# Kernel optimization log

Hardware: AMD Instinct MI355X
Metric: run time of the kernel (lower is better)

## Reference

```python
import math
import jax, jax.numpy as jnp
from jax import lax
import numpy as np

D_MODEL = 1024
BATCH = 2
SEQ = 8192
DEPTH = 1
DEC_BATCH = 128
DEC_SEQ = 4
PAST_LEN = 2048
PAGE_SIZE = 128

H_M = 4
DH_M = 128
W_M = H_M * DH_M
CHUNK = 64
F_BIAS_LO = 3.0
F_BIAS_HI = 6.0
H_D = 4
DQK_D = 64
DV_D = 2 * DQK_D
W_D = H_D * DV_D
Q_BLOCK = 128
D_FF = 2816
CONV_W = 3
EPS = 1e-6
IN_SIZES = (W_M, W_M, W_M, W_M, 2 * H_M, H_D * 2 * DQK_D, H_D * 2 * DQK_D, W_D, D_MODEL, D_MODEL)
D_IN = 4 * W_M + 2 * H_M + 2 * H_D * 2 * DQK_D + W_D + 2 * D_MODEL


def rms_norm(x, g):
    xf = x.astype(jnp.float32)
    y = xf * lax.rsqrt(jnp.mean(xf * xf, axis=-1, keepdims=True) + EPS)
    return (y * g.astype(jnp.float32)).astype(x.dtype)


def adaln_terms(c, w_ada, b_ada):
    ada = jnp.einsum('bd,de->be', c, w_ada) + b_ada
    return jnp.split(ada[:, None, :], 6, axis=-1)


def split_columns(z):
    offsets = np.cumsum(np.array(IN_SIZES))[:-1].tolist()
    return jnp.split(z, offsets, axis=-1)


def chunk_len(t):
    return CHUNK if t % CHUNK == 0 else t


def mlstm_scan(q, k, v, i_raw, logf, C0, n0, m0):
    B, T, H, Dh = q.shape
    L = chunk_len(T)
    nc = T // L

    def to_chunks(a):
        return jnp.moveaxis(a.reshape((B, nc, L) + a.shape[2:]), 1, 0)

    causal = jnp.tril(jnp.ones((L, L), dtype=bool))[None, :, :, None]

    def step(carry, blk):
        C, n, m = carry
        qb, kb, vb, ib, fb = blk
        F = jnp.cumsum(fb, axis=1)
        a = ib - F
        m_t = F + jnp.maximum(m[:, None, :], lax.cummax(a, axis=1))
        logD = jnp.where(causal, F[:, :, None, :] + a[:, None, :, :] - m_t[:, :, None, :], -jnp.inf)
        s = jnp.einsum('bthd,bshd->btsh', qb, kb) * jnp.exp(logD)
        inter = jnp.exp(F + m[:, None, :] - m_t)
        num = jnp.einsum('btsh,bshv->bthv', s, vb) + inter[..., None] * jnp.einsum('bhvd,bthd->bthv', C, qb)
        den = jnp.sum(s, axis=2) + inter * jnp.einsum('bhd,bthd->bth', n, qb)
        h = num / jnp.maximum(jnp.abs(den), jnp.exp(-m_t))[..., None]
        m_end = m_t[:, -1]
        F_end = F[:, -1]
        w_end = jnp.exp(F_end[:, None, :] + a - m_end[:, None, :])
        decay = jnp.exp(F_end + m - m_end)
        C_new = decay[..., None, None] * C + jnp.einsum('bsh,bshv,bshd->bhvd', w_end, vb, kb)
        n_new = decay[..., None] * n + jnp.einsum('bsh,bshd->bhd', w_end, kb)
        return (C_new, n_new, m_end), h

    blocks = (to_chunks(q), to_chunks(k), to_chunks(v), to_chunks(i_raw), to_chunks(logf))
    (C, n, m), hs = lax.scan(step, (C0, n0, m0), blocks)
    return jnp.moveaxis(hs, 0, 1).reshape(B, T, H, Dh), C, n, m


def mlstm_branch(mq, mk, mv, mo, mif, b_if, g_norm, C0, n0, m0):
    B, T, _ = mq.shape
    f32 = jnp.float32
    q = mq.astype(f32).reshape(B, T, H_M, DH_M)
    k = mk.astype(f32).reshape(B, T, H_M, DH_M) * (DH_M ** -0.5)
    v = mv.astype(f32).reshape(B, T, H_M, DH_M)
    gates = mif.astype(f32) + b_if.astype(f32)
    i_raw = gates[..., :H_M]
    logf = jax.nn.log_sigmoid(gates[..., H_M:])
    h, C, n, m = mlstm_scan(q, k, v, i_raw, logf, C0.astype(f32), n0.astype(f32), m0.astype(f32))
    h = rms_norm(h, g_norm.reshape(H_M, DH_M)).astype(mq.dtype)
    out = jax.nn.sigmoid(mo) * h.reshape(B, T, W_M)
    return out, C, n, m


def diff_attend(q1, q2, k1, k2, v, mask, lam):
    scale = DQK_D ** -0.5
    s1 = jnp.einsum('bqhd,bkhd->bhqk', q1, k1).astype(jnp.float32) * scale
    s2 = jnp.einsum('bqhd,bkhd->bhqk', q2, k2).astype(jnp.float32) * scale
    s1 = jnp.where(mask, s1, -jnp.inf)
    s2 = jnp.where(mask, s2, -jnp.inf)
    a = jax.nn.softmax(s1, axis=-1) - lam * jax.nn.softmax(s2, axis=-1)
    return jnp.einsum('bhqk,bkhv->bqhv', a.astype(v.dtype), v)


def diff_branch(dq, dk, dv, lq1, lk1, lq2, lk2, g_norm, lam_init, past_k, past_v):
    B, T, _ = dq.shape
    f32 = jnp.float32
    q = dq.reshape(B, T, H_D, 2 * DQK_D)
    k_rows = dk.reshape(B, T, H_D, 2 * DQK_D)
    v_rows = dv.reshape(B, T, H_D, DV_D)
    lam = (jnp.exp(jnp.sum(lq1.astype(f32) * lk1.astype(f32)))
           - jnp.exp(jnp.sum(lq2.astype(f32) * lk2.astype(f32))) + lam_init)
    q1, q2 = q[..., :DQK_D], q[..., DQK_D:]
    if past_k is None:
        k1, k2 = k_rows[..., :DQK_D], k_rows[..., DQK_D:]
        nb = T // Q_BLOCK
        key_pos = jnp.arange(T)

        def block(args):
            bi, qb1, qb2 = args
            q_pos = bi * Q_BLOCK + jnp.arange(Q_BLOCK)
            return diff_attend(qb1, qb2, k1, k2, v_rows, key_pos[None, :] <= q_pos[:, None], lam)

        def to_blocks(a):
            return jnp.moveaxis(a.reshape(B, nb, Q_BLOCK, H_D, DQK_D), 1, 0)

        o = lax.map(block, (jnp.arange(nb), to_blocks(q1), to_blocks(q2)))
        o = jnp.moveaxis(o, 0, 1).reshape(B, T, H_D, DV_D)
    else:
        past_len = past_k.shape[1]
        k_all = jnp.concatenate([past_k.astype(k_rows.dtype), k_rows], axis=1)
        v_all = jnp.concatenate([past_v.astype(v_rows.dtype), v_rows], axis=1)
        mask = jnp.arange(past_len + T)[None, :] <= past_len + jnp.arange(T)[:, None]
        o = diff_attend(q1, q2, k_all[..., :DQK_D], k_all[..., DQK_D:], v_all, mask, lam)
    o = rms_norm(o, g_norm.reshape(H_D, DV_D)) * (1.0 - lam_init)
    return o.reshape(B, T, W_D), k_rows, v_rows


def conv_ffn(h, w_up, conv_w, conv_b, w_down, conv_state):
    T = h.shape[1]
    u = jnp.einsum('btd,df->btf', h, w_up)
    a, b = u[..., :D_FF], u[..., D_FF:]
    a_ext = jnp.concatenate([conv_state.astype(a.dtype), a], axis=1)
    conv = conv_b
    for j in range(CONV_W):
        conv = conv + conv_w[j] * a_ext[:, j:j + T]
    out = jnp.einsum('btf,fd->btd', jax.nn.gelu(conv, approximate=True) * b, w_down)
    return out, a_ext[:, -(CONV_W - 1):]


def layer_forward(x, c, p, lam_init, past_k, past_v, C0, n0, m0, conv0):
    shift1, scale1, gate1, shift2, scale2, gate2 = adaln_terms(c, p['w_ada'], p['b_ada'])
    h = rms_norm(x, p['g_pre_mix']) * (1.0 + scale1) + shift1
    z = jnp.einsum('btd,de->bte', h, p['w_in'])
    mq, mk, mv, mo, mif, dq, dk, dv, gm, gd = split_columns(z)
    hm, C, n, m = mlstm_branch(mq, mk, mv, mo, mif, p['b_if'], p['g_mlstm'], C0, n0, m0)
    hd, k_rows, v_rows = diff_branch(dq, dk, dv, p['lq1'], p['lk1'], p['lq2'], p['lk2'],
                                     p['g_diff'], lam_init, past_k, past_v)
    merged = (jax.nn.sigmoid(gm) * jnp.einsum('btw,wd->btd', hm, p['w_proj_m'])
              + jax.nn.sigmoid(gd) * jnp.einsum('btw,wd->btd', hd, p['w_proj_d']))
    y = jnp.einsum('btd,de->bte', merged, p['w_out'])
    x = x + gate1 * rms_norm(y, p['g_post_mix'])
    h2 = rms_norm(x, p['g_pre_ffn']) * (1.0 + scale2) + shift2
    f, conv_new = conv_ffn(h2, p['w_up'], p['conv_w'], p['conv_b'], p['w_down'], conv0)
    x = x + gate2 * rms_norm(f, p['g_post_ffn'])
    return x, k_rows, v_rows, C, n, m, conv_new


def setup_inputs(seed: int = 0) -> dict:
    key = jax.random.key(seed)
    ks = jax.random.split(key, 40)
    n_pages = PAST_LEN // PAGE_SIZE
    n_used = DEC_BATCH * n_pages
    n_pool = (n_used * 5) // 4

    def nrm(k, shape, scale=1.0):
        return scale * jax.random.normal(k, shape, jnp.float32)

    def gain(k, shape):
        return 1.0 + 0.05 * jax.random.normal(k, shape, jnp.float32)

    page_table = jax.random.permutation(ks[6], n_pool)[:n_used].reshape(DEC_BATCH, n_pages).astype(jnp.int32)
    f_bias = jnp.broadcast_to(jnp.linspace(F_BIAS_LO, F_BIAS_HI, H_M, dtype=jnp.float32), (DEPTH, H_M))
    b_if = jnp.concatenate([nrm(ks[16], (DEPTH, H_M), 0.1), f_bias + nrm(ks[17], (DEPTH, H_M), 0.1)], axis=-1)
    return {
        'x_prompt': nrm(ks[0], (BATCH, SEQ, D_MODEL)),
        'x_sample': nrm(ks[1], (DEC_BATCH, DEC_SEQ, D_MODEL)),
        'c_prompt': nrm(ks[2], (BATCH, D_MODEL)),
        'c_sample': nrm(ks[3], (DEC_BATCH, D_MODEL)),
        'cache_k': nrm(ks[4], (DEPTH, n_pool, PAGE_SIZE, H_D, 2 * DQK_D)),
        'cache_v': nrm(ks[5], (DEPTH, n_pool, PAGE_SIZE, H_D, DV_D)),
        'page_table': page_table,
        'state_C': nrm(ks[7], (DEPTH, DEC_BATCH, H_M, DH_M, DH_M), 0.1),
        'state_n': nrm(ks[8], (DEPTH, DEC_BATCH, H_M, DH_M), 0.1),
        'state_m': jax.random.uniform(ks[9], (DEPTH, DEC_BATCH, H_M), jnp.float32, 0.0, 4.0),
        'state_conv': nrm(ks[10], (DEPTH, DEC_BATCH, CONV_W - 1, D_FF)),
        'w_ada': nrm(ks[11], (DEPTH, D_MODEL, 6 * D_MODEL), 0.5 * D_MODEL ** -0.5),
        'b_ada': nrm(ks[12], (DEPTH, 6 * D_MODEL), 0.01),
        'g_pre_mix': gain(ks[13], (DEPTH, D_MODEL)),
        'g_post_mix': gain(ks[14], (DEPTH, D_MODEL)),
        'w_in': nrm(ks[15], (DEPTH, D_MODEL, D_IN), D_MODEL ** -0.5),
        'b_if': b_if,
        'g_mlstm': gain(ks[18], (DEPTH, W_M)),
        'lambda_q1': nrm(ks[19], (DEPTH, DQK_D), 0.1),
        'lambda_k1': nrm(ks[20], (DEPTH, DQK_D), 0.1),
        'lambda_q2': nrm(ks[21], (DEPTH, DQK_D), 0.1),
        'lambda_k2': nrm(ks[22], (DEPTH, DQK_D), 0.1),
        'g_diff': gain(ks[23], (DEPTH, W_D)),
        'w_proj_m': nrm(ks[24], (DEPTH, W_M, D_MODEL), W_M ** -0.5),
        'w_proj_d': nrm(ks[25], (DEPTH, W_D, D_MODEL), W_D ** -0.5),
        'w_out': nrm(ks[26], (DEPTH, D_MODEL, D_MODEL), D_MODEL ** -0.5),
        'g_pre_ffn': gain(ks[27], (DEPTH, D_MODEL)),
        'g_post_ffn': gain(ks[28], (DEPTH, D_MODEL)),
        'w_up': nrm(ks[29], (DEPTH, D_MODEL, 2 * D_FF), D_MODEL ** -0.5),
        'conv_w': nrm(ks[30], (DEPTH, CONV_W, D_FF), CONV_W ** -0.5),
        'conv_b': nrm(ks[31], (DEPTH, D_FF), 0.01),
        'w_down': nrm(ks[32], (DEPTH, D_FF, D_MODEL), D_FF ** -0.5),
    }


def reference(x_prompt, x_sample, c_prompt, c_sample, cache_k, cache_v, page_table,
              state_C, state_n, state_m, state_conv, w_ada, b_ada, g_pre_mix, g_post_mix,
              w_in, b_if, g_mlstm, lambda_q1, lambda_k1, lambda_q2, lambda_k2, g_diff,
              w_proj_m, w_proj_d, w_out, g_pre_ffn, g_post_ffn, w_up, conv_w, conv_b, w_down):
    f32 = jnp.float32
    B = x_prompt.shape[0]
    n_seq, n_pages = page_table.shape
    page = cache_k.shape[2]
    xp, xs = x_prompt, x_sample
# ... rest of the reference not shown
```

## Files before the change

### kernel.hip

```cpp
#include <hip/hip_runtime.h>
#include <cstdio>
#include <cstdint>

#define LAS __attribute__((address_space(3)))
#define GAS __attribute__((address_space(1)))
typedef unsigned short bf16_t;
typedef short bf16x8 __attribute__((ext_vector_type(8)));
typedef short s16x4 __attribute__((ext_vector_type(4)));
typedef short v4i16_t __attribute__((ext_vector_type(4)));
typedef float f32x2 __attribute__((ext_vector_type(2)));
typedef float f32x4 __attribute__((ext_vector_type(4)));
typedef float f32x16 __attribute__((ext_vector_type(16)));
typedef unsigned u32x2 __attribute__((ext_vector_type(2)));
typedef unsigned u32x4 __attribute__((ext_vector_type(4)));
typedef __bf16 bf16x2_t __attribute__((ext_vector_type(2)));
typedef GAS unsigned gu32;

constexpr int DM = 1024, TP = 8192, MP = 16384, MS = 512, MT = MP + MS;
constexpr int NSEQ = 128, TS = 4, NPAGES = 16, PAGE = 128, PAST = 2048;
constexpr int DIN = 5640, ZP = 5632, DFF = 2816;
constexpr int ZQ = 0, ZK = 512, ZV = 1024, ZO = 1536, ZDQ = 2048, ZDK = 2560, ZDV = 3072, ZGM = 3584, ZGD = 4608;
constexpr float EPS = 1e-6f, LAM_INIT = 0.2f, LOG2E = 1.4426950408889634f;
constexpr float QSCALE = 0.125f * LOG2E;
constexpr float KSCALE = 0.08838834764831845f;
// ... 262 lines not shown
#define FP_WdownT ((bf16_t*)(F.a->ws + WS_WDOWN))
#define FP_WoutT ((bf16_t*)(F.a->ws + WS_WOUT))
#define FP_WpmT ((bf16_t*)(F.a->ws + WS_WPM))
#define FP_WpdT ((bf16_t*)(F.a->ws + WS_WPD))
#define FP_H1 ((bf16_t*)(F.a->ws + WS_H1))
#define FP_Z ((bf16_t*)(F.a->ws + WS_Z))
#define FP_CPREV ((bf16_t*)(F.a->ws + WS_CPREV))
#define FP_HM ((bf16_t*)(F.a->ws + WS_HM))
#define FP_HD ((bf16_t*)(F.a->ws + WS_HD))
#define FP_MG ((bf16_t*)(F.a->ws + WS_MG))
#define FP_UA ((bf16_t*)(F.a->ws + WS_UA))
#define FP_UB ((bf16_t*)(F.a->ws + WS_UB))
#define FP_GB ((bf16_t*)(F.a->ws + WS_G))
#define FP_ADA ((float*)(F.a->ws + WS_ADA))
#define FP_IG ((float*)(F.a->ws + WS_IG))
#define FP_LF ((float*)(F.a->ws + WS_LF))
#define FP_ST ((float*)(F.a->ws + WS_ST))
#define FP_NU ((float*)(F.a->ws + WS_NU))
#define FP_NPREV ((float*)(F.a->ws + WS_NPREV))
#define FP_MPREV ((float*)(F.a->ws + WS_MPREV))
#define FP_U ((float*)(F.a->ws + WS_U))
#define FP_O1 ((float*)(F.a->ws + WS_O1))
#define FP_O2 ((float*)(F.a->ws + WS_O2))
#define FP_Y ((float*)(F.a->ws + WS_Y))
#define FP_out (F.a->out)


__device__ __forceinline__ void transpose_item(const float* W, int pitch, int scol0, int K, bf16_t* WT, int drow0, LAS float* scr, int kb, int nb, int lane) {
    const int k0 = 64 * kb, n0 = 32 * nb;
#pragma unroll 8
    for (int i = 0; i < 32; ++i) { const int kk = 2 * i + (lane >> 5); scr[kk * 33 + (lane & 31)] = W[(size_t)(k0 + kk) * pitch + scol0 + n0 + (lane & 31)]; }
    asm volatile("s_waitcnt lgkmcnt(0)" ::: "memory");
    const int c = lane & 7;
#pragma unroll
    for (int j = 0; j < 4; ++j) { const int n = (lane >> 3) + 8 * j; const LAS float* s = scr + (8 * c) * 33 + n;
        u32x4 o; o.x = pk2(s[0 * 33], s[1 * 33]); o.y = pk2(s[2 * 33], s[3 * 33]); o.z = pk2(s[4 * 33], s[5 * 33]); o.w = pk2(s[6 * 33], s[7 * 33]);
        *(u32x4*)(WT + (size_t)(drow0 + n0 + n) * K + k0 + 8 * c) = o; }
    asm volatile("s_waitcnt lgkmcnt(0)" ::: "memory");
}
__device__ __forceinline__ void p0_transposes(const Frame& F) {
    LAS float* scr = (LAS float*)(F.lds + 40960 + F.wave * 8448);
    const int gw = F.vcu * NWAVES + F.wave, NGW = F.G * NWAVES;
    constexpr int I0 = 16 * 64, I1 = 16 * 112, I2 = 8 * 32, I3 = 8 * 32, I4 = 16 * 32, I5 = 16 * 176, I6 = 44 * 32;
    constexpr int NITEMS = I0 + I1 + I2 + I3 + I4 + I5 + I6;
    for (int it = gw; it < NITEMS; it += NGW) {
        int r = it;
        if (r < I0) { transpose_item(FP_w_in, DIN, 0, 1024, FP_WinT, 0, scr, r / 64, r % 64, F.lane); continue; } r -= I0;
// ... 85 lines not shown
        if (pn >= 10 && pn < 14) { const int kv = pn >= 12; const int c = col - (kv ? ZDV : ZDK);
            float* o = row < MP ? out + (kv ? OFF_VP : OFF_KP) + (size_t)row * 512 + c : out + (kv ? OFF_VS : OFF_KS) + (size_t)(row - MP) * 512 + c;
            *(f32x4*)o = v0; *(f32x4*)(o + 4) = v1; }
        *(bf16x8*)(Z + (size_t)row * ZP + col) = pack8(v0 * sc, v1 * sc);
    }
};
struct EpiPM {
    const bf16_t* Z; bf16_t* MG;
    __device__ __forceinline__ void st4(int row, int col, f32x4 v) const {
        const u32x2 g = *(const u32x2*)(Z + (size_t)row * ZP + ZGM + col);
        u32x2 o; o.x = pk2(sigmoidf_(bflo(g.x)) * v.x, sigmoidf_(bfhi(g.x)) * v.y); o.y = pk2(sigmoidf_(bflo(g.y)) * v.z, sigmoidf_(bfhi(g.y)) * v.w);
        *(u32x2*)(MG + (size_t)row * DM + col) = o; }
    __device__ __forceinline__ void st8(int row, int col, f32x4 v0, f32x4 v1) const { st4(row, col, v0); st4(row, col + 4, v1); }
};
struct EpiPD {
    const bf16_t* Z; bf16_t* MG;
    __device__ __forceinline__ void st4(int row, int col, f32x4 v) const {
        const u32x2 g = *(const u32x2*)(Z + (size_t)row * ZP + ZGD + col); const u32x2 p = *(const u32x2*)(MG + (size_t)row * DM + col);
        u32x2 o; o.x = pk2(bflo(p.x) + sigmoidf_(bflo(g.x)) * v.x, bfhi(p.x) + sigmoidf_(bfhi(g.x)) * v.y); o.y = pk2(bflo(p.y) + sigmoidf_(bflo(g.y)) * v.z, bfhi(p.y) + sigmoidf_(bfhi(g.y)) * v.w);
        *(u32x2*)(MG + (size_t)row * DM + col) = o; }
    __device__ __forceinline__ void st8(int row, int col, f32x4 v0, f32x4 v1) const { st4(row, col, v0); st4(row, col + 4, v1); }
};
struct EpiF32 {
    float* Y;
    __device__ __forceinline__ void st4(int row, int col, f32x4 v) const { *(f32x4*)(Y + (size_t)row * DM + col) = v; }
    __device__ __forceinline__ void st8(int row, int col, f32x4 v0, f32x4 v1) const { st4(row, col, v0); st4(row, col + 4, v1); }
};
struct EpiUp {
    bf16_t* UA; bf16_t* UB; float* out;
    __device__ __forceinline__ void st8(int row, int col, f32x4 v0, f32x4 v1) const {
        if (col < DFF) {
            *(bf16x8*)(UA + (size_t)row * DFF + col) = pack8(v0, v1);
            if (row < MP) { const int t = row & (TP - 1); if (t >= TP - 2) { float* o = out + OFF_CVP + ((size_t)(row >> 13) * 2 + (t - (TP - 2))) * DFF + col; *(f32x4*)o = v0; *(f32x4*)(o + 4) = v1; } }
            else { const int t = (row - MP) & 3; if (t >= 2) { float* o = out + OFF_CVS + ((size_t)((row - MP) >> 2) * 2 + (t - 2)) * DFF + col; *(f32x4*)o = v0; *(f32x4*)(o + 4) = v1; } }
        } else *(bf16x8*)(UB + (size_t)row * DFF + (col - DFF)) = pack8(v0, v1);
    }
};
template <class Epi>
__device__ __forceinline__ void skinny_gemm(const Frame& F, const bf16_t* A, const bf16_t* Bt, int K, const Epi& E) {
    const int lane = F.lane, r = lane & 31, h = lane >> 5, ct = F.wave & 1, kq = F.wave >> 1, Kq = K >> 2;
    LAS float* part = (LAS float*)F.lds;
    for (int task = F.vcu; task < 256; task += F.G) {
        const int rt = task >> 4, cg = task & 15;
        const bf16_t* ap = A + (size_t)(32 * rt + r) * K + kq * Kq + 8 * h;
        const bf16_t* bp = Bt + (size_t)(64 * cg + 32 * ct + r) * K + kq * Kq + 8 * h;
        f32x16 acc; for (int i = 0; i < 16; ++i) acc[i] = 0.f;
#pragma unroll 4
        for (int s = 0; s < Kq / 16; ++s) { const bf16x8 a = *(const bf16x8*)(ap + 16 * s), b = *(const bf16x8*)(bp + 16 * s); acc = MFMA32(b, a, acc); }
#pragma unroll
// ... 104 lines not shown
      if (tid == 0) FP_out[OFF_MS + u] = m_end; }
    WG_BAR();
}
__device__ __forceinline__ void mlstm_scan_item(const Frame& F, int item) {
    const int bh = item >> 5, j = item & 31, e = 512 * j + F.tid; const bool nthr = (j == 0 && F.tid < 128);
    float C = 0.f, m = 0.f, nacc = 0.f;
    const float* Ub = FP_U + (size_t)bh * 128 * 16384 + e; bf16_t* Cp = FP_CPREV + (size_t)bh * 128 * 16384 + e;
    for (int c0 = 0; c0 < 128; c0 += 32) {
        float uu[32], un[32];
#pragma unroll
        for (int i = 0; i < 32; ++i) { uu[i] = Ub[(size_t)(c0 + i) * 16384]; un[i] = nthr ? FP_NU[(size_t)(bh * 128 + c0 + i) * 128 + F.tid] : 0.f; }
#pragma unroll
        for (int i = 0; i < 32; ++i) { const int c = c0 + i; const float fs = FP_ST[2 * (bh * 128 + c)], ml = FP_ST[2 * (bh * 128 + c) + 1];
            Cp[(size_t)c * 16384] = f2bf(C);
            if (nthr) FP_NPREV[(size_t)(bh * 128 + c) * 128 + F.tid] = nacc;
            if (j == 0 && F.tid == 0) FP_MPREV[bh * 128 + c] = m;
            const float mn = fs + fmaxf(m, ml), dec = __expf(fs + m - mn), sc = __expf(fs + ml - mn);
            C = dec * C + sc * uu[i]; nacc = dec * nacc + sc * un[i]; m = mn; }
    }
    FP_out[OFF_CP + (size_t)bh * 16384 + e] = C;
    if (nthr) FP_out[OFF_NP + bh * 128 + F.tid] = nacc;
    if (j == 0 && F.tid == 0) FP_out[OFF_MP + bh] = m;
}
__device__ __forceinline__ void mlstm_C_unit(const Frame& F, int u) {
    const int bh = u >> 7, c = u & 127, b = bh >> 2, h = bh & 3, m0 = b * TP + c * 64;
    const int tid = F.tid, lane = F.lane, wid = F.wave, r32 = lane & 31, hi = lane >> 5;
    LAS unsigned char* Vt = F.lds; LAS float* Fa = (LAS float*)(F.lds + 20480); LAS float* aa = Fa + 64; LAS float* Aa = aa + 64; LAS float* dqp = Aa + 64;   LAS float* ssq = dqp + 512;
    if (wid == 0) {
        const float lf = FP_LF[(size_t)(m0 + lane) * 4 + h], ig = FP_IG[(size_t)(m0 + lane) * 4 + h];
        const float Fc = wave_scan_sum(lf, lane), a = ig - Fc, Ac = wave_scan_max(a, lane);
        Fa[lane] = Fc; aa[lane] = a; Aa[lane] = Ac;
    }
#pragma unroll
    for (int i = 0; i < 2; ++i) { const int idx = tid + 512 * i, row = idx >> 4, ch = idx & 15;
        *(LAS u32x4*)(Vt + row * VROW + ch * 16) = *(const u32x4*)(FP_Z + (size_t)(m0 + row) * ZP + ZV + h * 128 + ch * 8); }
    { const int t = tid & 63, part = tid >> 6; const bf16_t* qp = FP_Z + (size_t)(m0 + t) * ZP + ZQ + h * 128 + 16 * part; const float* np = FP_NPREV + (size_t)u * 128 + 16 * part;
      f32x4 q0, q1, q2, q3; unpack8(*(const u32x4*)qp, q0, q1); unpack8(*(const u32x4*)(qp + 8), q2, q3);
      const f32x4 n0 = *(const f32x4*)np, n1 = *(const f32x4*)(np + 4), n2 = *(const f32x4*)(np + 8), n3 = *(const f32x4*)(np + 12);
      const f32x4 s = q0 * n0 + q1 * n1 + q2 * n2 + q3 * n3; dqp[part * 64 + t] = (s.x + s.y) + (s.z + s.w); }
    WG_BAR();
    const int vt = wid & 3, tt = wid >> 2, t = 32 * tt + r32;
    const float mprev = FP_MPREV[u];
    const float Ft = Fa[t], At = Aa[t], mxt = fmaxf(mprev, At), mt = Ft + mxt, inter = __expf(mprev - mxt);
    bf16x8 qf[8];
    { const bf16_t* qp = FP_Z + (size_t)(m0 + t) * ZP + ZQ + h * 128 + 8 * hi;
#pragma unroll
      for (int st = 0; st < 8; ++st) qf[st] = *(const bf16x8*)(qp + 16 * st); }
    f32x16 acc; for (int i = 0; i < 16; ++i) acc[i] = 0.f;
    { const bf16_t* cp = FP_CPREV + (size_t)u * 16384 + (size_t)(32 * vt + r32) * 128 + 8 * hi;
#pragma unroll
      for (int st = 0; st < 8; ++st) acc = MFMA32(*(const bf16x8*)(cp + 16 * st), qf[st], acc); }
#pragma unroll
    for (int i = 0; i < 16; ++i) acc[i] *= inter;
    float den = 0.f;
    const int vh = (lane >> 4) & 1, q4 = (lane & 15) >> 2, p = lane & 3;
    const int lbase = (4 * hi + q4) * VROW + (32 * vt + 16 * vh + 4 * p) * 2;
    for (int sub = 0; sub <= tt; ++sub) {
        f32x16 sacc; for (int i = 0; i < 16; ++i) sacc[i] = 0.f;
        { const bf16_t* kp = FP_Z + (size_t)(m0 + 32 * sub + r32) * ZP + ZK + h * 128 + 8 * hi;
#pragma unroll
          for (int st = 0; st < 8; ++st) sacc = MFMA32(*(const bf16x8*)(kp + 16 * st), qf[st], sacc); }
#pragma unroll
        for (int g = 0; g < 4; ++g) { const f32x4 av = *(const LAS f32x4*)(aa + 32 * sub + 8 * g + 4 * hi);
#pragma unroll
            for (int k = 0; k < 4; ++k) { const int s = 32 * sub + 8 * g + 4 * hi + k; const float wgt = (s <= t) ? __expf(av[k] - mxt) : 0.f; const float val = (s <= t) ? sacc[4 * g + k] * wgt : 0.f; sacc[4 * g + k] = val; den += val; } }
#pragma unroll
        for (int s2 = 0; s2 < 2; ++s2) {
            const bf16x8 pb = pack8((f32x4){sacc[8 * s2], sacc[8 * s2 + 1], sacc[8 * s2 + 2], sacc[8 * s2 + 3]}, (f32x4){sacc[8 * s2 + 4], sacc[8 * s2 + 5], sacc[8 * s2 + 6], sacc[8 * s2 + 7]});
            const LAS unsigned char* va = Vt + lbase + (32 * sub + 16 * s2) * VROW;
            acc = MFMA32(cat4(tr_rd(va), tr_rd(va + 8 * VROW)), pb, acc);
        }
    }
    den += __shfl_xor(den, 32);
    float dq = 0.f;
#pragma unroll
    for (int k = 0; k < 8; ++k) dq += dqp[k * 64 + t];
    den += inter * dq;
    const float rden = 1.f / fmaxf(fabsf(den), __expf(-mt));
    float ss = 0.f;
#pragma unroll
    for (int i = 0; i < 16; ++i) { acc[i] *= rden; ss += acc[i] * acc[i]; }
    ss += __shfl_xor(ss, 32);
    if (hi == 0) ssq[vt * 64 + t] = ss;
    WG_BAR();
    const float rms = rsqrtf((ssq[t] + ssq[64 + t] + ssq[128 + t] + ssq[192 + t]) * (1.f / 128.f) + EPS);
#pragma unroll
    for (int g = 0; g < 4; ++g) { const int v = 32 * vt + 8 * g + 4 * hi;
        const f32x4 gv = *(const f32x4*)(FP_g_mlstm + h * 128 + v); const u32x2 mo = *(const u32x2*)(FP_Z + (size_t)(m0 + t) * ZP + ZO + h * 128 + v);
        u32x2 o; o.x = pk2(acc[4 * g] * rms * gv.x * sigmoidf_(bflo(mo.x)), acc[4 * g + 1] * rms * gv.y * sigmoidf_(bfhi(mo.x)));
        o.y = pk2(acc[4 * g + 2] * rms * gv.z * sigmoidf_(bflo(mo.y)), acc[4 * g + 3] * rms * gv.w * sigmoidf_(bfhi(mo.y)));
        *(u32x2*)(FP_HM + (size_t)(m0 + t) * 512 + h * 128 + v) = o; }
    WG_BAR();
}
constexpr int AT_SLOT = 24576, AT_VOFF = 8192, AT_NSLOT = 3;
constexpr float AT_THR = 8.f;
__device__ __forceinline__ void glds16(const void* gsrc, unsigned lds_dst) { unsigned keep;
    asm volatile("s_mov_b32 %0, m0\n\ts_mov_b32 m0, %2\n\ts_nop 0\n\tglobal_load_lds_dwordx4 %1, off\n\ts_mov_b32 m0, %0" : "=&s"(keep) : "v"(gsrc), "s"(lds_dst) : "memory"); }
#define AT_WAIT_BAR(N) asm volatile("s_waitcnt vmcnt(" #N ") lgkmcnt(0)\n\ts_barrier" ::: "memory")
__device__ __forceinline__ void attn_half_unit(const Frame& F, int bh, int qb, int map, float* Odst) {
    int tid_ = F.tid; asm volatile("" : "+v"(tid_));
    const int b = bh >> 2, h = bh & 3, lane = tid_ & 63, wid = F.wave, r32 = lane & 31, hi = lane >> 5;
    const int rowbase = b * TP, q0 = qb * 256, qrow = q0 + 32 * wid + r32;
    const bf16_t* Zb = FP_Z + (size_t)rowbase * ZP;
    const unsigned lds0 = (unsigned)(uintptr_t)F.lds;
    const bf16_t* ksrc = Zb + (size_t)lane * ZP + ZDK + h * 128 + map * 64 + wid * 8;
    const bf16_t* vsrc0 = Zb + (size_t)(((2 * wid) & 3) * 16 + (lane >> 2)) * ZP + ZDV + h * 128 + ((2 * wid) >> 2) * 32 + (lane & 3) * 8;
    const bf16_t* vsrc1 = vsrc0 + (size_t)16 * ZP;
    const unsigned kdst = lds0 + wid * 1024, vdst = lds0 + AT_VOFF + 2 * wid * 1024;
#define AT_DMA(t, slot) do { const size_t adv_ = (size_t)(t) * 64 * ZP; const unsigned so_ = (unsigned)(slot) * AT_SLOT; \
        glds16(ksrc + adv_, (unsigned)__builtin_amdgcn_readfirstlane(kdst + so_)); glds16(vsrc0 + adv_, (unsigned)__builtin_amdgcn_readfirstlane(vdst + so_)); \
        glds16(vsrc1 + adv_, (unsigned)__builtin_amdgcn_readfirstlane(vdst + so_ + 1024u)); } while (0)
    bf16x8 qf[4];
    { const bf16_t* qp = Zb + (size_t)qrow * ZP + ZDQ + h * 128 + map * 64 + 8 * hi;
#pragma unroll
      for (int st = 0; st < 4; ++st) qf[st] = *(const bf16x8*)(qp + 16 * st); }
// ... 165 lines not shown
        }
#pragma unroll
        for (int c = 0; c < 8; ++c) { acc[c].x += __shfl_xor(acc[c].x, 32); acc[c].y += __shfl_xor(acc[c].y, 32); acc[c].z += __shfl_xor(acc[c].z, 32); acc[c].w += __shfl_xor(acc[c].w, 32);
            if (hh == 0) *(LAS f32x4*)(part + (wid * 8 + c) * 128 + 4 * l5) = acc[c]; }
    }
    WG_BAR();
    { const int t = tid >> 7, v = tid & 127; float o1 = 0.f, o2 = 0.f;
#pragma unroll
      for (int w = 0; w < 8; ++w) { o1 += part[(w * 8 + t) * 128 + v]; o2 += part[(w * 8 + 4 + t) * 128 + v]; }
      const float ov = o1 * rlv[t] - lam * o2 * rlv[4 + t];
      const float ssw = wave_sum(ov * ov); if (lane == 0) red[wid] = ssw;
      WG_BAR();
      const float rms = rsqrtf((red[2 * t] + red[2 * t + 1]) * (1.f / 128.f) + EPS) * (1.f - LAM_INIT);
      FP_HD[(size_t)(mrow + t) * 512 + h * 128 + v] = f2bf(ov * rms * FP_g_diff[h * 128 + v]); }
    WG_BAR();
}
__device__ __forceinline__ void rows_post_mix(const Frame& F) {
    const int lane = F.lane, gw = F.vcu * NWAVES + F.wave, NGW = F.G * NWAVES;
    const int r_lo = (int)(((long)gw * MT) / NGW), r_hi = (int)(((long)(gw + 1) * MT) / NGW);
    f32x4 gpm[4], gpf[4], g1[4], sh2[4], sc2[4], yn[4], xn[4];
#pragma unroll
    for (int j = 0; j < 4; ++j) { gpm[j] = *(const f32x4*)(FP_g_post_mix + 4 * lane + 256 * j); gpf[j] = *(const f32x4*)(FP_g_pre_ffn + 4 * lane + 256 * j); g1[j] = gpm[j]; sh2[j] = gpm[j]; sc2[j] = gpm[j]; yn[j] = gpm[j]; xn[j] = gpm[j]; }
    int ccur = -1;
    if (r_lo < r_hi) { const float* xr = xrow_of(F, r_lo); const float* yr = FP_Y + (size_t)r_lo * DM;
#pragma unroll
        for (int j = 0; j < 4; ++j) { yn[j] = *(const f32x4*)(yr + 4 * lane + 256 * j); xn[j] = *(const f32x4*)(xr + 4 * lane + 256 * j); } }
    for (int m = r_lo; m < r_hi; ++m) {
        f32x4 y[4], x1[4]; float ss = 0.f;
#pragma unroll
        for (int j = 0; j < 4; ++j) { y[j] = yn[j]; x1[j] = xn[j]; }
        if (m + 1 < r_hi) { const float* xr = xrow_of(F, m + 1); const float* yr = FP_Y + (size_t)(m + 1) * DM;
#pragma unroll
            for (int j = 0; j < 4; ++j) { yn[j] = *(const f32x4*)(yr + 4 * lane + 256 * j); xn[j] = *(const f32x4*)(xr + 4 * lane + 256 * j); } }
        const int cr = crow_of(m);
        if (cr != ccur) { ccur = cr; const float* ada = FP_ADA + (size_t)cr * 6144;
#pragma unroll
            for (int j = 0; j < 4; ++j) { const int c = 4 * lane + 256 * j; g1[j] = *(const f32x4*)(ada + 2048 + c) * gpm[j]; sh2[j] = *(const f32x4*)(ada + 3072 + c); sc2[j] = (*(const f32x4*)(ada + 4096 + c) + 1.f) * gpf[j]; } }
#pragma unroll
        for (int j = 0; j < 4; ++j) ss += (y[j].x * y[j].x + y[j].y * y[j].y) + (y[j].z * y[j].z + y[j].w * y[j].w);
        const float rs = rsqrtf(wave_sum(ss) * (1.f / DM) + EPS); float s1 = 0.f;
#pragma unroll
        for (int j = 0; j < 4; ++j) { const int c = 4 * lane + 256 * j;
            x1[j] = x1[j] + g1[j] * (y[j] * rs); *(f32x4*)(FP_out + OFF_Y + (size_t)m * DM + c) = x1[j];
            s1 += (x1[j].x * x1[j].x + x1[j].y * x1[j].y) + (x1[j].z * x1[j].z + x1[j].w * x1[j].w); }
        const float r1 = rsqrtf(wave_sum(s1) * (1.f / DM) + EPS);
#pragma unroll
        for (int j = 0; j < 4; ++j) { const int c = 4 * lane + 256 * j;
            const f32x4 hv = (x1[j] * r1) * sc2[j] + sh2[j]; u32x2 o; o.x = pk2(hv.x, hv.y); o.y = pk2(hv.z, hv.w); *(u32x2*)(FP_H1 + (size_t)m * DM + c) = o; }
    }
}
__device__ __forceinline__ void rows_final(const Frame& F) {
    const int lane = F.lane, gw = F.vcu * NWAVES + F.wave, NGW = F.G * NWAVES;
    const int r_lo = (int)(((long)gw * MT) / NGW), r_hi = (int)(((long)(gw + 1) * MT) / NGW);
    f32x4 gpf[4], g2[4], yn[4], xn[4];
#pragma unroll
    for (int j = 0; j < 4; ++j) { gpf[j] = *(const f32x4*)(FP_g_post_ffn + 4 * lane + 256 * j); g2[j] = gpf[j]; yn[j] = gpf[j]; xn[j] = gpf[j]; }
    int ccur = -1;
    if (r_lo < r_hi) { const float* xr = FP_out + OFF_Y + (size_t)r_lo * DM; const float* yr = FP_Y + (size_t)r_lo * DM;
#pragma unroll
        for (int j = 0; j < 4; ++j) { yn[j] = *(const f32x4*)(yr + 4 * lane + 256 * j); xn[j] = *(const f32x4*)(xr + 4 * lane + 256 * j); } }
    for (int m = r_lo; m < r_hi; ++m) {
        f32x4 y[4], x1[4]; float ss = 0.f;
#pragma unroll
        for (int j = 0; j < 4; ++j) { y[j] = yn[j]; x1[j] = xn[j]; }
        if (m + 1 < r_hi) { const float* xr = FP_out + OFF_Y + (size_t)(m + 1) * DM; const float* yr = FP_Y + (size_t)(m + 1) * DM;
#pragma unroll
            for (int j = 0; j < 4; ++j) { yn[j] = *(const f32x4*)(yr + 4 * lane + 256 * j); xn[j] = *(const f32x4*)(xr + 4 * lane + 256 * j); } }
        const int cr = crow_of(m);
        if (cr != ccur) { ccur = cr; const float* ada = FP_ADA + (size_t)cr * 6144;
#pragma unroll
            for (int j = 0; j < 4; ++j) g2[j] = *(const f32x4*)(ada + 5120 + 4 * lane + 256 * j) * gpf[j]; }
#pragma unroll
        for (int j = 0; j < 4; ++j) ss += (y[j].x * y[j].x + y[j].y * y[j].y) + (y[j].z * y[j].z + y[j].w * y[j].w);
        const float rs = rsqrtf(wave_sum(ss) * (1.f / DM) + EPS);
#pragma unroll
        for (int j = 0; j < 4; ++j) *(f32x4*)(FP_out + OFF_Y + (size_t)m * DM + 4 * lane + 256 * j) = x1[j] + g2[j] * (y[j] * rs);
    }
}
__device__ __forceinline__ float gelu_tanh(float x) { const float u = 1.5957691216057308f * (x + 0.044715f * x * x * x); return x * __builtin_amdgcn_rcpf(1.f + __builtin_amdgcn_exp2f(-u * LOG2E)); }
__device__ __forceinline__ void geglu_hist(const Frame& F, int m, int f0, f32x4& p10, f32x4& p11, f32x4& p20, f32x4& p21) {
    const f32x4 z4 = {0.f, 0.f, 0.f, 0.f};
    if (m < MP) { const int t = m & (TP - 1);
        if (t >= 1) unpack8(*(const u32x4*)(FP_UA + (size_t)(m - 1) * DFF + f0), p10, p11); else { p10 = z4; p11 = z4; }
        if (t >= 2) unpack8(*(const u32x4*)(FP_UA + (size_t)(m - 2) * DFF + f0), p20, p21); else { p20 = z4; p21 = z4; }
    } else { const int t = (m - MP) & 3, n = (m - MP) >> 2; const float* st = FP_state_conv + (size_t)n * 2 * DFF + f0;
        if (t >= 1) unpack8(*(const u32x4*)(FP_UA + (size_t)(m - 1) * DFF + f0), p10, p11); else { p10 = *(const f32x4*)(st + DFF); p11 = *(const f32x4*)(st + DFF + 4); }
        if (t >= 2) unpack8(*(const u32x4*)(FP_UA + (size_t)(m - 2) * DFF + f0), p20, p21);
        else if (t == 1) { p20 = *(const f32x4*)(st + DFF); p21 = *(const f32x4*)(st + DFF + 4); } else { p20 = *(const f32x4*)st; p21 = *(const f32x4*)(st + 4); } }
}
__device__ __forceinline__ void geglu_phase(const Frame& F) {
// ... 66 lines not shown
    F.lds = (LAS unsigned char*)lds_raw;
    F.tid = threadIdx.x; F.lane = F.tid & 63; F.wave = __builtin_amdgcn_readfirstlane(F.tid >> 6);
    F.G = gridDim.x; { const int bx = blockIdx.x; F.vcu = (F.G % 8 == 0) ? (bx % 8) * (F.G / 8) + bx / 8 : bx; }
    F.a = &args; unsigned char* ws = args.ws;
    volatile LAS unsigned* MISC = (volatile LAS unsigned*)(F.lds + MISC_OFF);
    for (int u = F.tid; u < (LDS_BYTES - RING_BYTES) / 4; u += NTHR) ((LAS unsigned*)(F.lds + RING_BYTES))[u] = 0u;
    __syncthreads();
    const int lo = args.ph_lo, hi = args.ph_hi;
    const bool multi = (hi - lo) > 1;
    XcdBarrier bar; bar.bar = (unsigned*)(ws + WS_CTL) + CW_BAR; bar.x = 0; bar.st = nullptr;
    if (multi) bar = xcd_barrier_post((unsigned*)(ws + WS_CTL) + CW_BAR, MISC + 8);
#define IN(k) (lo <= (k) && (k) < hi)
#define SEAM(k) do { if (IN(k) && IN((k) + 1)) xcd_barrier(bar); } while (0)

#define DUP(k, ...) do { { __VA_ARGS__ } if ((DUPMASK >> (k)) & 1) { __VA_ARGS__ } } while (0)
    if (IN(0)) { DUP(0,  p0_ada(F); p0_transposes(F); ); } SEAM(0);
    if (IN(1)) { DUP(1,  p1_norm_gates(F); WG_BAR(); ); } SEAM(1);
    if (IN(2)) { DUP(2,  pg8::Gemm g{FP_H1, FP_WinT, MT, ZP, DM}; pg8::StaticOrder S; S.init(MT, ZP, F.G, (int)blockIdx.x); EpiZ E{FP_Z, FP_out}; pg8::gemm_phase(F.lds, g, S, E); ); } SEAM(2);
    if (IN(3)) { DUP(3,  for (int i = 0; i < 4; ++i) { const int u = F.vcu * 4 + i; if (u < 1024) mlstm_A_unit(F, u); }
                 if (F.G != 256) for (int u = 4 * F.G + F.vcu; u < 1024; u += F.G) mlstm_A_unit(F, u);
                 for (int u = F.vcu; u < 512; u += F.G) smlstm_unit(F, u); ); } SEAM(3);
    if (IN(4)) { DUP(4,  for (int it = F.vcu; it < 256; it += F.G) mlstm_scan_item(F, it); ); } SEAM(4);
    if (IN(5)) { attention_phase(F, MISC); } SEAM(5);
    if (IN(6)) { DUP(6,  for (int i = 0; i < 4; ++i) { const int u = F.vcu * 4 + i; if (u < 1024) mlstm_C_unit(F, u); }
                 if (F.G != 256) for (int u = 4 * F.G + F.vcu; u < 1024; u += F.G) mlstm_C_unit(F, u);
                 attn_combine_rows(F); ); } SEAM(6);
    if (IN(7)) { DUP(7,  pg8::Gemm g{FP_HM, FP_WpmT, MP, DM, 512}; pg8::StaticOrder S; S.init(MP, DM, F.G, (int)blockIdx.x); EpiPM E{FP_Z, FP_MG}; pg8::gemm_phase(F.lds, g, S, E);
                 skinny_gemm(F, FP_HM + (size_t)MP * 512, FP_WpmT, 512, E); ); } SEAM(7);
    if (IN(8)) { pg8::Gemm g{FP_HD, FP_WpdT, MP, DM, 512}; pg8::StaticOrder S; S.init(MP, DM, F.G, (int)blockIdx.x); EpiPD E{FP_Z, FP_MG}; pg8::gemm_phase(F.lds, g, S, E);
                 skinny_gemm(F, FP_HD + (size_t)MP * 512, FP_WpdT, 512, E); } SEAM(8);
    if (IN(9)) { DUP(9,  pg8::Gemm g{FP_MG, FP_WoutT, MP, DM, DM}; pg8::StaticOrder S; S.init(MP, DM, F.G, (int)blockIdx.x); EpiF32 E{FP_Y}; pg8::gemm_phase(F.lds, g, S, E);
                 skinny_gemm(F, FP_MG + (size_t)MP * DM, FP_WoutT, DM, E); ); } SEAM(9);
    if (IN(10)) { DUP(10,  rows_post_mix(F); ); } SEAM(10);
    if (IN(11)) { DUP(11,  pg8::Gemm g{FP_H1, FP_WupT, MT, 2 * DFF, DM}; pg8::StaticOrder S; S.init(MT, 2 * DFF, F.G, (int)blockIdx.x); EpiUp E{FP_UA, FP_UB, FP_out}; pg8::gemm_phase(F.lds, g, S, E); ); } SEAM(11);
    if (IN(12)) { DUP(12,  geglu_phase(F); ); } SEAM(12);
    if (IN(13)) { DUP(13,  pg8::Gemm g{FP_GB, FP_WdownT, MP, DM, DFF}; pg8::StaticOrder S; S.init(MP, DM, F.G, (int)blockIdx.x); EpiF32 E{FP_Y}; pg8::gemm_phase(F.lds, g, S, E);
                  skinny_gemm(F, FP_GB + (size_t)MP * DFF, FP_WdownT, DFF, E); ); } SEAM(13);
    if (IN(14)) { rows_final(F); }
#undef DUP
#undef IN
#undef SEAM
}

#ifndef MK_ONE_LAUNCH
#define MK_ONE_LAUNCH 1
#endif
extern "C" void kernel_launch(void* const* d_in, const int* in_sizes, int n_in, void* d_out, int out_size, void* d_ws, size_t ws_size, hipStream_t stream) {
    static int grid = 0;
// ... 22 lines not shown
```

Measured before the change: 1.522 ms.

## Restructure mLSTM output stage into 4-chunk groups and store GEMM outputs as bf16

The mLSTM chunk-output unit is reorganized so that each workgroup handles four chunks at once, with two waves per chunk. Each wave owns all four V tiles of its rows. V is loaded into LDS through async global-to-LDS copies, the q·n dot product and the RMS reduction now stay within a wave, and two workgroup barriers are removed. Separately, the fp32 intermediate Y buffer written by the out-proj and down-proj GEMMs becomes bf16, halving that write/read traffic at a cost in precision before the residual add. The new unit raises register pressure (four f32x16 accumulators) and relies on glds16 being defined elsewhere.

```diff
diff --git a/kernel.hip b/kernel.hip
--- a/kernel.hip
+++ b/kernel.hip
@@ -308,7 +308,7 @@
 #define FP_U ((float*)(F.a->ws + WS_U))
 #define FP_O1 ((float*)(F.a->ws + WS_O1))
 #define FP_O2 ((float*)(F.a->ws + WS_O2))
-#define FP_Y ((float*)(F.a->ws + WS_Y))
+#define FP_Y ((bf16_t*)(F.a->ws + WS_Y))
 #define FP_out (F.a->out)
 
 
@@ -440,9 +440,9 @@
     __device__ __forceinline__ void st8(int row, int col, f32x4 v0, f32x4 v1) const { st4(row, col, v0); st4(row, col + 4, v1); }
 };
 struct EpiF32 {
-    float* Y;
-    __device__ __forceinline__ void st4(int row, int col, f32x4 v) const { *(f32x4*)(Y + (size_t)row * DM + col) = v; }
-    __device__ __forceinline__ void st8(int row, int col, f32x4 v0, f32x4 v1) const { st4(row, col, v0); st4(row, col + 4, v1); }
+    bf16_t* Y;
+    __device__ __forceinline__ void st4(int row, int col, f32x4 v) const { u32x2 o; o.x = pk2(v.x, v.y); o.y = pk2(v.z, v.w); *(u32x2*)(Y + (size_t)row * DM + col) = o; }
+    __device__ __forceinline__ void st8(int row, int col, f32x4 v0, f32x4 v1) const { *(bf16x8*)(Y + (size_t)row * DM + col) = pack8(v0, v1); }
 };
 struct EpiUp {
     bf16_t* UA; bf16_t* UB; float* out;
@@ -593,39 +593,49 @@
     if (nthr) FP_out[OFF_NP + bh * 128 + F.tid] = nacc;
     if (j == 0 && F.tid == 0) FP_out[OFF_MP + bh] = m;
 }
-__device__ __forceinline__ void mlstm_C_unit(const Frame& F, int u) {
-    const int bh = u >> 7, c = u & 127, b = bh >> 2, h = bh & 3, m0 = b * TP + c * 64;
-    const int tid = F.tid, lane = F.lane, wid = F.wave, r32 = lane & 31, hi = lane >> 5;
-    LAS unsigned char* Vt = F.lds; LAS float* Fa = (LAS float*)(F.lds + 20480); LAS float* aa = Fa + 64; LAS float* Aa = aa + 64; LAS float* dqp = Aa + 64;   LAS float* ssq = dqp + 512;
-    if (wid == 0) {
+__device__ __forceinline__ void glds16(const void* gsrc, unsigned lds_dst);
+__device__ __forceinline__ void mlstm_C_group(const Frame& F, int grp) {
+    int tid_ = F.tid; asm volatile("" : "+v"(tid_));
+    const int lane = tid_ & 63, wid = F.wave, r32 = lane & 31, hi = lane >> 5, ci = wid >> 1, tt = wid & 1;
+    const int u = 4 * grp + ci, bh = u >> 7, c = u & 127, b = bh >> 2, h = bh & 3, m0 = b * TP + c * 64;
+    LAS unsigned char* Vt = F.lds + ci * 16384;
+    LAS float* Fa = (LAS float*)(F.lds + 65536 + wid * 1024); LAS float* aa = Fa + 64; LAS float* Aa = aa + 64;
+    {
+        const unsigned lds0 = (unsigned)(uintptr_t)Vt;
+#pragma unroll
+        for (int k = 0; k < 8; ++k) { const int bb = 8 * tt + k, c4 = bb >> 2, kg = bb & 3;
+            glds16(FP_Z + (size_t)(m0 + kg * 16 + (lane >> 2)) * ZP + ZV + h * 128 + c4 * 32 + (lane & 3) * 8, (unsigned)__builtin_amdgcn_readfirstlane(lds0 + bb * 1024)); }
+    }
+    {
         const float lf = FP_LF[(size_t)(m0 + lane) * 4 + h], ig = FP_IG[(size_t)(m0 + lane) * 4 + h];
         const float Fc = wave_scan_sum(lf, lane), a = ig - Fc, Ac = wave_scan_max(a, lane);
         Fa[lane] = Fc; aa[lane] = a; Aa[lane] = Ac;
     }
-#pragma unroll
-    for (int i = 0; i < 2; ++i) { const int idx = tid + 512 * i, row = idx >> 4, ch = idx & 15;
-        *(LAS u32x4*)(Vt + row * VROW + ch * 16) = *(const u32x4*)(FP_Z + (size_t)(m0 + row) * ZP + ZV + h * 128 + ch * 8); }
-    { const int t = tid & 63, part = tid >> 6; const bf16_t* qp = FP_Z + (size_t)(m0 + t) * ZP + ZQ + h * 128 + 16 * part; const float* np = FP_NPREV + (size_t)u * 128 + 16 * part;
-      f32x4 q0, q1, q2, q3; unpack8(*(const u32x4*)qp, q0, q1); unpack8(*(const u32x4*)(qp + 8), q2, q3);
-      const f32x4 n0 = *(const f32x4*)np, n1 = *(const f32x4*)(np + 4), n2 = *(const f32x4*)(np + 8), n3 = *(const f32x4*)(np + 12);
-      const f32x4 s = q0 * n0 + q1 * n1 + q2 * n2 + q3 * n3; dqp[part * 64 + t] = (s.x + s.y) + (s.z + s.w); }
-    WG_BAR();
-    const int vt = wid & 3, tt = wid >> 2, t = 32 * tt + r32;
+    const int t = 32 * tt + r32;
     const float mprev = FP_MPREV[u];
-    const float Ft = Fa[t], At = Aa[t], mxt = fmaxf(mprev, At), mt = Ft + mxt, inter = __expf(mprev - mxt);
     bf16x8 qf[8];
     { const bf16_t* qp = FP_Z + (size_t)(m0 + t) * ZP + ZQ + h * 128 + 8 * hi;
 #pragma unroll
       for (int st = 0; st < 8; ++st) qf[st] = *(const bf16x8*)(qp + 16 * st); }
-    f32x16 acc; for (int i = 0; i < 16; ++i) acc[i] = 0.f;
-    { const bf16_t* cp = FP_CPREV + (size_t)u * 16384 + (size_t)(32 * vt + r32) * 128 + 8 * hi;
-#pragma unroll
-      for (int st = 0; st < 8; ++st) acc = MFMA32(*(const bf16x8*)(cp + 16 * st), qf[st], acc); }
-#pragma unroll
-    for (int i = 0; i < 16; ++i) acc[i] *= inter;
+    const float Ft = Fa[t], At = Aa[t], mxt = fmaxf(mprev, At), mt = Ft + mxt, inter = __expf(mprev - mxt);
+    float dq = 0.f;
+    { const float* np = FP_NPREV + (size_t)u * 128 + 8 * hi;
+#pragma unroll
+      for (int st = 0; st < 8; ++st) { const f32x4 n0 = *(const f32x4*)(np + 16 * st), n1 = *(const f32x4*)(np + 16 * st + 4); f32x4 q0, q1; unpack8(__builtin_bit_cast(u32x4, qf[st]), q0, q1);
+          dq += (q0.x * n0.x + q0.y * n0.y) + (q0.z * n0.z + q0.w * n0.w) + (q1.x * n1.x + q1.y * n1.y) + (q1.z * n1.z + q1.w * n1.w); } }
+    dq += __shfl_xor(dq, 32);
+    f32x16 acc[4];
+#pragma unroll
+    for (int vt = 0; vt < 4; ++vt) { for (int i = 0; i < 16; ++i) acc[vt][i] = 0.f;
+        const bf16_t* cp = FP_CPREV + (size_t)u * 16384 + (size_t)(32 * vt + r32) * 128 + 8 * hi;
+#pragma unroll
+        for (int st = 0; st < 8; ++st) acc[vt] = MFMA32(*(const bf16x8*)(cp + 16 * st), qf[st], acc[vt]);
+#pragma unroll
+        for (int i = 0; i < 16; ++i) acc[vt][i] *= inter; }
+    asm volatile("s_waitcnt vmcnt(0) lgkmcnt(0)\n\ts_barrier" ::: "memory");
     float den = 0.f;
     const int vh = (lane >> 4) & 1, q4 = (lane & 15) >> 2, p = lane & 3;
-    const int lbase = (4 * hi + q4) * VROW + (32 * vt + 16 * vh + 4 * p) * 2;
+    const int vlane = (4 * hi + q4) * 64 + (16 * vh + 4 * p) * 2;
     for (int sub = 0; sub <= tt; ++sub) {
         f32x16 sacc; for (int i = 0; i < 16; ++i) sacc[i] = 0.f;
         { const bf16_t* kp = FP_Z + (size_t)(m0 + 32 * sub + r32) * ZP + ZK + h * 128 + 8 * hi;
@@ -634,34 +644,32 @@
 #pragma unroll
         for (int g = 0; g < 4; ++g) { const f32x4 av = *(const LAS f32x4*)(aa + 32 * sub + 8 * g + 4 * hi);
 #pragma unroll
-            for (int k = 0; k < 4; ++k) { const int s = 32 * sub + 8 * g + 4 * hi + k; const float wgt = (s <= t) ? __expf(av[k] - mxt) : 0.f; const float val = (s <= t) ? sacc[4 * g + k] * wgt : 0.f; sacc[4 * g + k] = val; den += val; } }
+            for (int k = 0; k < 4; ++k) { const int sidx = 32 * sub + 8 * g + 4 * hi + k; const float wgt = (sidx <= t) ? __expf(av[k] - mxt) : 0.f; const float val = (sidx <= t) ? sacc[4 * g + k] * wgt : 0.f; sacc[4 * g + k] = val; den += val; } }
 #pragma unroll
         for (int s2 = 0; s2 < 2; ++s2) {
             const bf16x8 pb = pack8((f32x4){sacc[8 * s2], sacc[8 * s2 + 1], sacc[8 * s2 + 2], sacc[8 * s2 + 3]}, (f32x4){sacc[8 * s2 + 4], sacc[8 * s2 + 5], sacc[8 * s2 + 6], sacc[8 * s2 + 7]});
-            const LAS unsigned char* va = Vt + lbase + (32 * sub + 16 * s2) * VROW;
-            acc = MFMA32(cat4(tr_rd(va), tr_rd(va + 8 * VROW)), pb, acc);
+            const LAS unsigned char* va = Vt + vlane + (2 * sub + s2) * 1024;
+#pragma unroll
+            for (int vt = 0; vt < 4; ++vt) acc[vt] = MFMA32(cat4(tr_rd(va + vt * 4096), tr_rd(va + vt * 4096 + 512)), pb, acc[vt]);
         }
     }
     den += __shfl_xor(den, 32);
-    float dq = 0.f;
-#pragma unroll
-    for (int k = 0; k < 8; ++k) dq += dqp[k * 64 + t];
     den += inter * dq;
     const float rden = 1.f / fmaxf(fabsf(den), __expf(-mt));
     float ss = 0.f;
 #pragma unroll
-    for (int i = 0; i < 16; ++i) { acc[i] *= rden; ss += acc[i] * acc[i]; }
+    for (int vt = 0; vt < 4; ++vt) for (int i = 0; i < 16; ++i) { acc[vt][i] *= rden; ss += acc[vt][i] * acc[vt][i]; }
     ss += __shfl_xor(ss, 32);
-    if (hi == 0) ssq[vt * 64 + t] = ss;
-    WG_BAR();
-    const float rms = rsqrtf((ssq[t] + ssq[64 + t] + ssq[128 + t] + ssq[192 + t]) * (1.f / 128.f) + EPS);
-#pragma unroll
-    for (int g = 0; g < 4; ++g) { const int v = 32 * vt + 8 * g + 4 * hi;
-        const f32x4 gv = *(const f32x4*)(FP_g_mlstm + h * 128 + v); const u32x2 mo = *(const u32x2*)(FP_Z + (size_t)(m0 + t) * ZP + ZO + h * 128 + v);
-        u32x2 o; o.x = pk2(acc[4 * g] * rms * gv.x * sigmoidf_(bflo(mo.x)), acc[4 * g + 1] * rms * gv.y * sigmoidf_(bfhi(mo.x)));
-        o.y = pk2(acc[4 * g + 2] * rms * gv.z * sigmoidf_(bflo(mo.y)), acc[4 * g + 3] * rms * gv.w * sigmoidf_(bfhi(mo.y)));
-        *(u32x2*)(FP_HM + (size_t)(m0 + t) * 512 + h * 128 + v) = o; }
-    WG_BAR();
+    const float rms = rsqrtf(ss * (1.f / 128.f) + EPS);
+#pragma unroll
+    for (int vt = 0; vt < 4; ++vt)
+#pragma unroll
+        for (int g = 0; g < 4; ++g) { const int v = 32 * vt + 8 * g + 4 * hi;
+            const f32x4 gv = *(const f32x4*)(FP_g_mlstm + h * 128 + v); const u32x2 mo = *(const u32x2*)(FP_Z + (size_t)(m0 + t) * ZP + ZO + h * 128 + v);
+            u32x2 o; o.x = pk2(acc[vt][4 * g] * rms * gv.x * sigmoidf_(bflo(mo.x)), acc[vt][4 * g + 1] * rms * gv.y * sigmoidf_(bfhi(mo.x)));
+            o.y = pk2(acc[vt][4 * g + 2] * rms * gv.z * sigmoidf_(bflo(mo.y)), acc[vt][4 * g + 3] * rms * gv.w * sigmoidf_(bfhi(mo.y)));
+            *(u32x2*)(FP_HM + (size_t)(m0 + t) * 512 + h * 128 + v) = o; }
+    asm volatile("s_waitcnt lgkmcnt(0)\n\ts_barrier" ::: "memory");
 }
 constexpr int AT_SLOT = 24576, AT_VOFF = 8192, AT_NSLOT = 3;
 constexpr float AT_THR = 8.f;
@@ -873,16 +881,16 @@
 #pragma unroll
     for (int j = 0; j < 4; ++j) { gpm[j] = *(const f32x4*)(FP_g_post_mix + 4 * lane + 256 * j); gpf[j] = *(const f32x4*)(FP_g_pre_ffn + 4 * lane + 256 * j); g1[j] = gpm[j]; sh2[j] = gpm[j]; sc2[j] = gpm[j]; yn[j] = gpm[j]; xn[j] = gpm[j]; }
     int ccur = -1;
-    if (r_lo < r_hi) { const float* xr = xrow_of(F, r_lo); const float* yr = FP_Y + (size_t)r_lo * DM;
-#pragma unroll
-        for (int j = 0; j < 4; ++j) { yn[j] = *(const f32x4*)(yr + 4 * lane + 256 * j); xn[j] = *(const f32x4*)(xr + 4 * lane + 256 * j); } }
+    if (r_lo < r_hi) { const float* xr = xrow_of(F, r_lo); const bf16_t* yr = FP_Y + (size_t)r_lo * DM;
+#pragma unroll
+        for (int j = 0; j < 4; ++j) { { const u32x2 yy = *(const u32x2*)(yr + 4 * lane + 256 * j); yn[j] = (f32x4){bflo(yy.x), bfhi(yy.x), bflo(yy.y), bfhi(yy.y)}; } xn[j] = *(const f32x4*)(xr + 4 * lane + 256 * j); } }
     for (int m = r_lo; m < r_hi; ++m) {
         f32x4 y[4], x1[4]; float ss = 0.f;
 #pragma unroll
         for (int j = 0; j < 4; ++j) { y[j] = yn[j]; x1[j] = xn[j]; }
-        if (m + 1 < r_hi) { const float* xr = xrow_of(F, m + 1); const float* yr = FP_Y + (size_t)(m + 1) * DM;
-#pragma unroll
-            for (int j = 0; j < 4; ++j) { yn[j] = *(const f32x4*)(yr + 4 * lane + 256 * j); xn[j] = *(const f32x4*)(xr + 4 * lane + 256 * j); } }
+        if (m + 1 < r_hi) { const float* xr = xrow_of(F, m + 1); const bf16_t* yr = FP_Y + (size_t)(m + 1) * DM;
+#pragma unroll
+            for (int j = 0; j < 4; ++j) { { const u32x2 yy = *(const u32x2*)(yr + 4 * lane + 256 * j); yn[j] = (f32x4){bflo(yy.x), bfhi(yy.x), bflo(yy.y), bfhi(yy.y)}; } xn[j] = *(const f32x4*)(xr + 4 * lane + 256 * j); } }
         const int cr = crow_of(m);
         if (cr != ccur) { ccur = cr; const float* ada = FP_ADA + (size_t)cr * 6144;
 #pragma unroll
@@ -907,16 +915,16 @@
 #pragma unroll
     for (int j = 0; j < 4; ++j) { gpf[j] = *(const f32x4*)(FP_g_post_ffn + 4 * lane + 256 * j); g2[j] = gpf[j]; yn[j] = gpf[j]; xn[j] = gpf[j]; }
     int ccur = -1;
-    if (r_lo < r_hi) { const float* xr = FP_out + OFF_Y + (size_t)r_lo * DM; const float* yr = FP_Y + (size_t)r_lo * DM;
-#pragma unroll
-        for (int j = 0; j < 4; ++j) { yn[j] = *(const f32x4*)(yr + 4 * lane + 256 * j); xn[j] = *(const f32x4*)(xr + 4 * lane + 256 * j); } }
+    if (r_lo < r_hi) { const float* xr = FP_out + OFF_Y + (size_t)r_lo * DM; const bf16_t* yr = FP_Y + (size_t)r_lo * DM;
+#pragma unroll
+        for (int j = 0; j < 4; ++j) { { const u32x2 yy = *(const u32x2*)(yr + 4 * lane + 256 * j); yn[j] = (f32x4){bflo(yy.x), bfhi(yy.x), bflo(yy.y), bfhi(yy.y)}; } xn[j] = *(const f32x4*)(xr + 4 * lane + 256 * j); } }
     for (int m = r_lo; m < r_hi; ++m) {
         f32x4 y[4], x1[4]; float ss = 0.f;
 #pragma unroll
         for (int j = 0; j < 4; ++j) { y[j] = yn[j]; x1[j] = xn[j]; }
-        if (m + 1 < r_hi) { const float* xr = FP_out + OFF_Y + (size_t)(m + 1) * DM; const float* yr = FP_Y + (size_t)(m + 1) * DM;
-#pragma unroll
-            for (int j = 0; j < 4; ++j) { yn[j] = *(const f32x4*)(yr + 4 * lane + 256 * j); xn[j] = *(const f32x4*)(xr + 4 * lane + 256 * j); } }
+        if (m + 1 < r_hi) { const float* xr = FP_out + OFF_Y + (size_t)(m + 1) * DM; const bf16_t* yr = FP_Y + (size_t)(m + 1) * DM;
+#pragma unroll
+            for (int j = 0; j < 4; ++j) { { const u32x2 yy = *(const u32x2*)(yr + 4 * lane + 256 * j); yn[j] = (f32x4){bflo(yy.x), bfhi(yy.x), bflo(yy.y), bfhi(yy.y)}; } xn[j] = *(const f32x4*)(xr + 4 * lane + 256 * j); } }
         const int cr = crow_of(m);
         if (cr != ccur) { ccur = cr; const float* ada = FP_ADA + (size_t)cr * 6144;
 #pragma unroll
@@ -1029,8 +1037,7 @@
                  for (int u = F.vcu; u < 512; u += F.G) smlstm_unit(F, u); ); } SEAM(3);
     if (IN(4)) { DUP(4,  for (int it = F.vcu; it < 256; it += F.G) mlstm_scan_item(F, it); ); } SEAM(4);
     if (IN(5)) { attention_phase(F, MISC); } SEAM(5);
-    if (IN(6)) { DUP(6,  for (int i = 0; i < 4; ++i) { const int u = F.vcu * 4 + i; if (u < 1024) mlstm_C_unit(F, u); }
-                 if (F.G != 256) for (int u = 4 * F.G + F.vcu; u < 1024; u += F.G) mlstm_C_unit(F, u);
+    if (IN(6)) { DUP(6,  for (int grp = F.vcu; grp < 256; grp += F.G) mlstm_C_group(F, grp);
                  attn_combine_rows(F); ); } SEAM(6);
     if (IN(7)) { DUP(7,  pg8::Gemm g{FP_HM, FP_WpmT, MP, DM, 512}; pg8::StaticOrder S; S.init(MP, DM, F.G, (int)blockIdx.x); EpiPM E{FP_Z, FP_MG}; pg8::gemm_phase(F.lds, g, S, E);
                  skinny_gemm(F, FP_HM + (size_t)MP * 512, FP_WpmT, 512, E); ); } SEAM(7);
```

Measured after the change: 1.471 ms. 1.03x faster.
